# Performance work log

Measured on AMD Instinct MI355X. Metric: run time of the kernel, lower is better.

## Reference

```python
"""Two-layer hybrid streaming-encoder trunk with parallel head groups (Hymba-style).

Each layer is a single mixer sub-layer with DeepNorm post-normalisation and adaLN
conditioning:
    shift, scale, gate = Linear(silu(c))
    h  = x * (1 + scale) + shift
    p  = h @ W_in                       (one combined projection, columns split among groups)
    yA = PoolMix(a) * silu(gA)          multi-scale trailing-mean pooling, 4 channel groups
    yB = u * (W_s LN(v) + b) * silu(gB) chunked spatial gating, 4 heads, 128-position blocks
    yC = StickBreak(q, k, v) * silu(gC) stick-breaking attention, 8 heads
    x  = LayerNorm(alpha * x + gate * concat(yA, yB, yC) @ W_out)
Inputs:  x (BATCH, SEQ, D_MODEL), c (BATCH, D_MODEL), per-layer weights stacked on DEPTH.
Output:  (BATCH, SEQ, D_MODEL).
"""
import jax, jax.numpy as jnp
from jax import lax
import numpy as np

D_MODEL = 1024
BATCH = 32
SEQ = 2048
DEPTH = 2

CHUNK = 64
HEAD_DIM = 64
POOL_WIDTH = D_MODEL // 4
POOL_WINDOWS = (2, 4, 8, 16)
POOL_GROUPS = len(POOL_WINDOWS)
POOL_GROUP_DIM = POOL_WIDTH // POOL_GROUPS
SGU_WIDTH = D_MODEL // 4
SGU_HEADS = SGU_WIDTH // HEAD_DIM
SGU_BLOCK = 2 * CHUNK
SB_WIDTH = D_MODEL - POOL_WIDTH - SGU_WIDTH
SB_HEADS = SB_WIDTH // HEAD_DIM
ATTN_BLOCK = 2 * CHUNK
IN_WIDTHS = (POOL_WIDTH, POOL_WIDTH,
             SGU_WIDTH, SGU_WIDTH, SGU_WIDTH,
             SB_WIDTH, SB_WIDTH, SB_WIDTH, SB_WIDTH)
IN_WIDTH = sum(IN_WIDTHS)
DN_ALPHA = (2 * DEPTH) ** 0.25
DN_BETA = (8 * DEPTH) ** -0.25
LN_EPS = 1e-5


def _layer_norm(x, g, b):
    xf = x.astype(jnp.float32)
    mu = jnp.mean(xf, axis=-1, keepdims=True)
    var = jnp.mean(jnp.square(xf - mu), axis=-1, keepdims=True)
    y = (xf - mu) * lax.rsqrt(var + LN_EPS)
    return (y * g.astype(jnp.float32) + b.astype(jnp.float32)).astype(x.dtype)


def _pool_mixer(a, w, scale):
    """a: (B,S,POOL_WIDTH). Trailing mean over window w_g minus the token, per-group linear, per-channel scale."""
    B, S, _ = a.shape
    af = a.astype(jnp.float32)
    cs = jnp.cumsum(af, axis=1)
    pos = jnp.arange(S)
    means = []
    for g, win in enumerate(POOL_WINDOWS):
        csg = cs[..., g * POOL_GROUP_DIM:(g + 1) * POOL_GROUP_DIM]
        lag = jnp.pad(csg, ((0, 0), (win, 0), (0, 0)))[:, :S]
        cnt = jnp.minimum(pos + 1, win).astype(jnp.float32)[None, :, None]
        means.append((csg - lag) / cnt)
    mean = jnp.stack(means, axis=2)
    d = (mean - af.reshape(B, S, POOL_GROUPS, POOL_GROUP_DIM)).astype(a.dtype)
    y = jnp.einsum('bsgc,gcd->bsgd', d, w).reshape(B, S, POOL_WIDTH)
    return y * scale


def _spatial_gating(u, v, ln_g, ln_b, w_s, b_s):
    """u, v: (B,S,SGU_WIDTH). u * (W_s LN(v) + b) inside 128-position blocks, chunk-causal mask."""
    B, S, _ = u.shape
    v = _layer_norm(v, ln_g, ln_b)
    t = jnp.arange(SGU_BLOCK)
    mask = (t[None, :] // CHUNK) <= (t[:, None] // CHUNK)
    w = jnp.where(mask[None], w_s, 0.0)
    vb = v.reshape(B, S // SGU_BLOCK, SGU_BLOCK, SGU_HEADS, HEAD_DIM)
    mixed = jnp.einsum('hts,bnshd->bnthd', w, vb) + b_s.T[None, None, :, :, None]
    return u * mixed.reshape(B, S, SGU_WIDTH)


def _stick_breaking(q, k, v):
    """q,k,v: (B,S,SB_WIDTH). A[t,s] = beta[t,s] * prod_{s<j<t}(1-beta[t,j]), s<t, no softmax."""
    B, S, _ = q.shape
    q = q.reshape(B, S, SB_HEADS, HEAD_DIM).transpose(0, 2, 1, 3)
    k = k.reshape(B, S, SB_HEADS, HEAD_DIM).transpose(0, 2, 1, 3)
    v = v.reshape(B, S, SB_HEADS, HEAD_DIM).transpose(0, 2, 1, 3)
    inv_sqrt_d = HEAD_DIM ** -0.5
    outs = []
    for i in range(S // ATTN_BLOCK):
        start = i * ATTN_BLOCK
        end = start + ATTN_BLOCK
        qb = q[:, :, start:end]
        kb = k[:, :, :end]
        vb = v[:, :, :end]
        z = jnp.einsum('bhtd,bhsd->bhts', qb, kb).astype(jnp.float32) * inv_sqrt_d
        tpos = start + jnp.arange(ATTN_BLOCK)
        spos = jnp.arange(end)
        mask = spos[None, :] < tpos[:, None]
        log_beta = jax.nn.log_sigmoid(z)
        log_1m_beta = jnp.where(mask, log_beta - z, 0.0)
        later = lax.cumsum(log_1m_beta, axis=3, reverse=True) - log_1m_beta
        a = jnp.where(mask, jnp.exp(log_beta + later), 0.0)
        outs.append(jnp.einsum('bhts,bhsd->bhtd', a.astype(v.dtype), vb))
    o = jnp.concatenate(outs, axis=2)
    return o.transpose(0, 2, 1, 3).reshape(B, S, SB_WIDTH)


def setup_inputs(seed: int = 0) -> dict:
    key = jax.random.key(seed)
    ks = jax.random.split(key, 16)
    f32 = jnp.float32
    nrm = lambda k, shape, s: jax.random.normal(k, shape, f32) * s
    x = jax.random.normal(ks[0], (BATCH, SEQ, D_MODEL), f32)
    c = jax.random.normal(ks[1], (BATCH, D_MODEL), f32)
    w_in = nrm(ks[2], (DEPTH, D_MODEL, IN_WIDTH), D_MODEL ** -0.5)
    pool_w = nrm(ks[3], (DEPTH, POOL_GROUPS, POOL_GROUP_DIM, POOL_GROUP_DIM), POOL_GROUP_DIM ** -0.5)
    pool_scale = 1.0 + nrm(ks[4], (DEPTH, POOL_WIDTH), 0.05)
    sgu_ln_g = 1.0 + nrm(ks[5], (DEPTH, SGU_WIDTH), 0.02)
    sgu_ln_b = nrm(ks[6], (DEPTH, SGU_WIDTH), 0.02)
    sgu_w = nrm(ks[7], (DEPTH, SGU_HEADS, SGU_BLOCK, SGU_BLOCK), SGU_BLOCK ** -0.5)
    sgu_b = 1.0 + nrm(ks[8], (DEPTH, SGU_HEADS, SGU_BLOCK), 0.02)
    w_out = nrm(ks[9], (DEPTH, D_MODEL, D_MODEL), DN_BETA * D_MODEL ** -0.5)
    ada_w = nrm(ks[10], (DEPTH, D_MODEL, 3 * D_MODEL), D_MODEL ** -0.5)
    ada_b = nrm(ks[11], (DEPTH, 3 * D_MODEL), 0.02)
    ln_g = 1.0 + nrm(ks[12], (DEPTH, D_MODEL), 0.02)
    ln_b = nrm(ks[13], (DEPTH, D_MODEL), 0.02)
    return {"x": x, "c": c, "w_in": w_in, "pool_w": pool_w, "pool_scale": pool_scale,
            "sgu_ln_g": sgu_ln_g, "sgu_ln_b": sgu_ln_b, "sgu_w": sgu_w, "sgu_b": sgu_b,
            "w_out": w_out, "ada_w": ada_w, "ada_b": ada_b, "ln_g": ln_g, "ln_b": ln_b}


def reference(x, c, w_in, pool_w, pool_scale, sgu_ln_g, sgu_ln_b, sgu_w, sgu_b,
              w_out, ada_w, ada_b, ln_g, ln_b):
    splits = list(np.cumsum(IN_WIDTHS)[:-1])
    for l in range(DEPTH):
        mod = jax.nn.silu(c) @ ada_w[l] + ada_b[l]
        shift, scale, gate = jnp.split(mod, 3, axis=-1)
        h = x * (1.0 + scale[:, None, :]) + shift[:, None, :]
        p = h @ w_in[l]
        a, g_a, u, v_sg, g_b, q, k, v_sb, g_c = jnp.split(p, splits, axis=-1)
        y_a = _pool_mixer(a, pool_w[l], pool_scale[l]) * jax.nn.silu(g_a)
        y_b = _spatial_gating(u, v_sg, sgu_ln_g[l], sgu_ln_b[l], sgu_w[l], sgu_b[l]) * jax.nn.silu(g_b)
        y_c = _stick_breaking(q, k, v_sb) * jax.nn.silu(g_c)
        y = jnp.concatenate([y_a, y_b, y_c], axis=-1) @ w_out[l]
        x = _layer_norm(DN_ALPHA * x + gate[:, None, :] * y, ln_g[l], ln_b[l])
    return x
```

## Files before the change

kernel.hip:

```cpp
#include <hip/hip_runtime.h>
#include <hip/hip_cooperative_groups.h>
#include <cstdio>
#include <cstdint>
namespace cg = cooperative_groups;
__device__ __forceinline__ int launder_v(int x) { asm volatile("" : "+v"(x)); return x; }
__device__ __forceinline__ int launder_s(int x) { asm volatile("" : "+s"(x)); return x; }
namespace pg8 {
#define PG8_LAS __attribute__((address_space(3)))
typedef unsigned short bf16_t;
typedef short bf16x8 __attribute__((ext_vector_type(8)));
typedef float f32x4 __attribute__((ext_vector_type(4)));
typedef unsigned u32x4 __attribute__((ext_vector_type(4)));
constexpr int BM = 256, BK = 64, HALF = 128, HTB = HALF * BK * 2  , STAGE_BYTES = 8 * HTB, NXCD = 8, WGM = 8;

__host__ __device__ __forceinline__ int lds_byte(int r, int c) { const int st = (r >> 4) * 2 + (c >> 5), rr = r & 15, cc = c & 31, ob = rr * 64 + cc * 2; return st * 1024 + (ob ^ (((ob >> 9) & 1) << 5)); }
__host__ __device__ __forceinline__ void stage_rc(int b, int& R, int& C) { const int st = b / 1024, sb = b % 1024, swz = sb ^ (((sb >> 9) & 1) << 5); R = (st >> 1) * 16 + swz / 64; C = (st & 1) * 32 + (swz % 64) / 2; }
__host__ __device__ __forceinline__ int perm32(int rho) { const int n = rho >> 4, i = rho & 15; return 8 * (i >> 2) + 4 * n + (i & 3); }

struct Unit { int pm, pn; };
struct Gemm { const bf16_t* A; const bf16_t* Bt; int M, N, K; };

struct StaticOrder {
    int nM, nN, nwg, G, c;
    __host__ __device__ void init(int M, int N, int G_, int c_) { nM = M / BM; nN = N / BM; nwg = nM * nN; G = G_; c = c_; }
// ... 285 lines not shown
    LDS_WAIT();
}

DI void phase0(const Params& P, LAS unsigned char* lds, int tid, int lane, int wave) {
    tid = launder_v(tid); lane = launder_v(lane); wave = launder_s(wave);
    bf16_t* win_t = (bf16_t*)(P.ws + WS_WIN); bf16_t* wout_t = (bf16_t*)(P.ws + WS_WOUT); float* mod = (float*)(P.ws + WS_MOD);
    for (int i = blockIdx.x * NTHREADS + tid; i < DEPTH * 4 * 128 * 128 / 8; i += gridDim.x * NTHREADS) {
        const f32x4 w0 = *(const f32x4*)(P.sgu_w + (size_t)i * 8), w1 = *(const f32x4*)(P.sgu_w + (size_t)i * 8 + 4);
        u32x4 o; o.x = pk2(w0[0], w0[1]); o.y = pk2(w0[2], w0[3]); o.z = pk2(w1[0], w1[1]); o.w = pk2(w1[2], w1[3]);
        *(u32x4*)(P.ws + WS_SGW + (size_t)i * 16) = o;
    }
    {
        LAS float* scr = (LAS float*)(lds + wave * 16384);
        const int gw = blockIdx.x * NWAVES + wave, NGW = gridDim.x * NWAVES;
        constexpr int I_IN = (D / 64) * (NIN / 32), I_OUT = (D / 64) * (D / 32);
        for (int it = gw; it < DEPTH * (I_IN + I_OUT); it += NGW) {
            const int l = it / (I_IN + I_OUT); int r = it % (I_IN + I_OUT);
            if (r < I_IN) transpose_item(P.w_in + (size_t)l * D * NIN, D, NIN, win_t + (size_t)l * NIN * D, scr, r, lane);
            else transpose_item(P.w_out + (size_t)l * D * D, D, D, wout_t + (size_t)l * D * D, scr, r - I_IN, lane);
        }
    }
    __syncthreads();
    LAS float* sc = (LAS float*)lds;
    for (int item = blockIdx.x; item < DEPTH * 96; item += gridDim.x) {
        const int l = item / 96, j0 = (item % 96) * 32;
        for (int e = tid; e < BATCH * D; e += NTHREADS) { const int b = e >> 10, k = e & 1023; sc[k * 32 + b] = silu_f(P.c[e]); }
        __syncthreads();
        const int j = tid & 31, ks = tid >> 5;
        float acc[32];
#pragma unroll
        for (int b = 0; b < 32; ++b) acc[b] = 0.f;
        const float* wp = P.ada_w + ((size_t)l * D + ks * 64) * 3072 + j0 + j;
#pragma unroll 2
        for (int kk = 0; kk < 64; ++kk) {
            const float w = wp[(size_t)kk * 3072];
            const LAS f32x4* s4 = (const LAS f32x4*)(sc + (ks * 64 + kk) * 32);
#pragma unroll
            for (int q = 0; q < 8; ++q) { const f32x4 v = s4[q]; acc[4 * q] += v[0] * w; acc[4 * q + 1] += v[1] * w; acc[4 * q + 2] += v[2] * w; acc[4 * q + 3] += v[3] * w; }
        }
        __syncthreads();
        LAS float* red = (LAS float*)lds;
#pragma unroll
        for (int b = 0; b < 32; ++b) red[(ks * 32 + b) * 32 + j] = acc[b];
        __syncthreads();
#pragma unroll
        for (int o2 = 0; o2 < 2; ++o2) {
            const int o = tid + o2 * NTHREADS, b = o >> 5, jj = o & 31;
            float s = P.ada_b[l * 3072 + j0 + jj];
#pragma unroll
            for (int q = 0; q < 16; ++q) s += red[(q * 32 + b) * 32 + jj];
            mod[((size_t)l * BATCH + b) * 3072 + j0 + jj] = s;
        }
        __syncthreads();
    }
}

template <int MODE>
DI void row_pass(const Params& P, int lane, int wave) {
    lane = launder_v(lane); wave = launder_s(wave);
    const int gw = blockIdx.x * NWAVES + wave, NGW = gridDim.x * NWAVES;
    const float* mod = (const float*)(P.ws + WS_MOD) + (MODE == 1 ? (size_t)BATCH * 3072 : 0);
    const float* pstat = (const float*)(P.ws + WS_PSTAT);
    float* rstat = (float*)(P.ws + WS_RSTAT);
    bf16_t* hb = (bf16_t*)(P.ws + WS_HB);
    const bf16_t* rsrc = (const bf16_t*)(P.ws + (MODE == 1 ? WS_R0 : WS_R1));
    const float* lg = P.ln_g + (MODE == 2 ? D : 0); const float* lb = P.ln_b + (MODE == 2 ? D : 0);
    constexpr int RU = 4;
    for (int row0 = gw * RU; row0 < MTOK; row0 += NGW * RU) {
        f32x4 v[RU][2][2];
        if (MODE == 0) {
#pragma unroll
            for (int u = 0; u < RU; ++u)
#pragma unroll
                for (int j = 0; j < 2; ++j) { const float* xp = P.x + (size_t)(row0 + u) * D + 8 * lane + 512 * j; v[u][j][0] = *(const f32x4*)xp; v[u][j][1] = *(const f32x4*)(xp + 4); }
        } else {
            u32x4 raw[RU][2];
#pragma unroll
            for (int u = 0; u < RU; ++u)
#pragma unroll
                for (int j = 0; j < 2; ++j) raw[u][j] = *(const u32x4*)(rsrc + (size_t)(row0 + u) * D + 8 * lane + 512 * j);
#pragma unroll
            for (int u = 0; u < RU; ++u)
#pragma unroll
                for (int j = 0; j < 2; ++j) {
                    v[u][j][0] = (f32x4){bflo(raw[u][j].x), bfhi(raw[u][j].x), bflo(raw[u][j].y), bfhi(raw[u][j].y)};
                    v[u][j][1] = (f32x4){bflo(raw[u][j].z), bfhi(raw[u][j].z), bflo(raw[u][j].w), bfhi(raw[u][j].w)};
                }
        }
        float mean[RU], rstd[RU];
#pragma unroll
        for (int u = 0; u < RU; ++u) { mean[u] = 0.f; rstd[u] = 1.f; }
        if (MODE != 0) {
            const f32x2_t st = *(const f32x2_t*)(pstat + ((size_t)(row0 + (lane >> 4)) * 16 + (lane & 15)) * 2);
            float s = st.x, ss = st.y;
#pragma unroll
            for (int o = 1; o < 16; o <<= 1) { s += __shfl_xor(s, o); ss += __shfl_xor(ss, o); }
            const float m = s * (1.f / D); const float var = fmaxf(ss * (1.f / D) - m * m, 0.f); const float rs = 1.f / sqrtf(var + LN_EPS);
            if (MODE == 1 && (lane & 15) == 0) { f32x2_t o = {m, rs}; *(f32x2_t*)(rstat + (size_t)(row0 + (lane >> 4)) * 2) = o; }
#pragma unroll
            for (int u = 0; u < RU; ++u) { mean[u] = __shfl(m, 16 * u); rstd[u] = __shfl(rs, 16 * u); }
        }
        const int b = row0 >> 11;
#pragma unroll
        for (int j = 0; j < 2; ++j)
#pragma unroll
            for (int q = 0; q < 2; ++q) {
                const int col = 8 * lane + 512 * j + 4 * q;
                f32x4 g = {1.f, 1.f, 1.f, 1.f}, bb = {0.f, 0.f, 0.f, 0.f}, sh = bb, scl = bb;
                if (MODE != 0) { g = *(const f32x4*)(lg + col); bb = *(const f32x4*)(lb + col); }
                if (MODE != 2) { sh = *(const f32x4*)(mod + (size_t)b * 3072 + col); scl = *(const f32x4*)(mod + (size_t)b * 3072 + 1024 + col); }
#pragma unroll
                for (int u = 0; u < RU; ++u) {
                    f32x4 w = v[u][j][q];
                    if (MODE != 0) w = (w - mean[u]) * rstd[u] * g + bb;
                    if (MODE == 2) *(f32x4*)(P.out + (size_t)(row0 + u) * D + col) = w;
                    else v[u][j][q] = w * (scl + 1.f) + sh;
                }
            }
        if (MODE != 2) {
#pragma unroll
            for (int u = 0; u < RU; ++u)
#pragma unroll
                for (int j = 0; j < 2; ++j) {
                    const f32x4 a = v[u][j][0], c = v[u][j][1];
                    u32x4 o; o.x = pk2(a[0], a[1]); o.y = pk2(a[2], a[3]); o.z = pk2(c[0], c[1]); o.w = pk2(c[2], c[3]);
                    *(u32x4*)(hb + (size_t)(row0 + u) * D + 8 * lane + 512 * j) = o;
                }
        }
    }
}

constexpr int VT_PITCH = 272;
constexpr int SG_OST = 36;
DI int vt_off(int ch) { return ch * VT_PITCH + (ch >> 6) * 32; }
DI void sgu_unit(const Params& P, int l, int unit, LAS unsigned char* lds, int tid, int lane, int wave) {
    const bf16_t* p = (const bf16_t*)(P.ws + WS_P); bf16_t* Y = (bf16_t*)(P.ws + WS_Y);
    const int tok0 = unit * 128;
    {
        const int s = tid >> 2, qd = tid & 3;
        const bf16_t* vp = p + (size_t)(tok0 + s) * NP + C_VS + qd * 64;
        u32x4 raw[8];
#pragma unroll
        for (int c = 0; c < 8; ++c) raw[c] = *(const u32x4*)(vp + 8 * c);
        float sm = 0.f, sq = 0.f;
#pragma unroll
        for (int c = 0; c < 8; ++c) {
            const float a0 = bflo(raw[c].x), a1 = bfhi(raw[c].x), a2 = bflo(raw[c].y), a3 = bfhi(raw[c].y), a4 = bflo(raw[c].z), a5 = bfhi(raw[c].z), a6 = bflo(raw[c].w), a7 = bfhi(raw[c].w);
            sm += ((a0 + a1) + (a2 + a3)) + ((a4 + a5) + (a6 + a7));
            sq += ((a0 * a0 + a1 * a1) + (a2 * a2 + a3 * a3)) + ((a4 * a4 + a5 * a5) + (a6 * a6 + a7 * a7));
        }
        sm += __shfl_xor(sm, 1); sq += __shfl_xor(sq, 1);
        sm += __shfl_xor(sm, 2); sq += __shfl_xor(sq, 2);
        const float mean = sm * (1.f / 256.f);
        const float var = fmaxf(sq * (1.f / 256.f) - mean * mean, 0.f);
        const float rstd = 1.f / sqrtf(var + LN_EPS);
        const float* gp = P.sgu_ln_g + l * 256 + qd * 64; const float* bp = P.sgu_ln_b + l * 256 + qd * 64;
        LAS bf16_t* vt = (LAS bf16_t*)(lds + vt_off(qd * 64) + s * 2);
#pragma unroll
        for (int c = 0; c < 8; ++c) {
            const f32x4 g0 = *(const f32x4*)(gp + 8 * c), g1 = *(const f32x4*)(gp + 8 * c + 4), b0 = *(const f32x4*)(bp + 8 * c), b1 = *(const f32x4*)(bp + 8 * c + 4);
            const float a[8] = {bflo(raw[c].x), bfhi(raw[c].x), bflo(raw[c].y), bfhi(raw[c].y), bflo(raw[c].z), bfhi(raw[c].z), bflo(raw[c].w), bfhi(raw[c].w)};
#pragma unroll
            for (int e = 0; e < 8; ++e) {
                const float gg = e < 4 ? g0[e & 3] : g1[e & 3], bb = e < 4 ? b0[e & 3] : b1[e & 3];
                vt[(8 * c + e) * (VT_PITCH / 2)] = (bf16_t)(pk2((a[e] - mean) * rstd * gg + bb, 0.f) & 0xffffu);
            }
        }
    }
    const int h = wave & 3, dblk = wave >> 2, r = lane & 31, hh = lane >> 5;
    const int ch = h * 64 + 32 * dblk + r;
    const bf16_t* wb = (const bf16_t*)(P.ws + WS_SGW) + ((size_t)(l * 4 + h) * 128 + r) * 128 + 8 * hh;
    bf16x8 af[24];
#pragma unroll
    for (int ks = 0; ks < 4; ++ks)
#pragma unroll
        for (int tb = 0; tb < 4; ++tb) af[ks * 4 + tb] = *(const bf16x8*)(wb + (size_t)(32 * tb) * 128 + 16 * ks);
#pragma unroll
    for (int ks = 4; ks < 8; ++ks)
#pragma unroll
        for (int tb = 2; tb < 4; ++tb) af[16 + (ks - 4) * 2 + (tb - 2)] = *(const bf16x8*)(wb + (size_t)(32 * tb) * 128 + 16 * ks);
    __syncthreads();
    f32x16 acc[4];
#pragma unroll
    for (int tb = 0; tb < 4; ++tb)
#pragma unroll
        for (int i = 0; i < 16; ++i) acc[tb][i] = 0.f;
#pragma unroll
    for (int ks = 0; ks < 8; ++ks) {
        const bf16x8 bfrag = *(const LAS bf16x8*)(lds + vt_off(ch) + (16 * ks + 8 * hh) * 2);
#pragma unroll
        for (int tb = (ks < 4 ? 0 : 2); tb < 4; ++tb)
            acc[tb] = MFMA32(ks < 4 ? af[ks * 4 + tb] : af[16 + (ks - 4) * 2 + (tb - 2)], bfrag, acc[tb]);
    }
    const int erow = lane >> 2, edc = lane & 3;
    const size_t ecol = (size_t)h * 64 + 32 * dblk + edc * 8;
    u32x4 uu[8], gg[8];
#pragma unroll
    for (int k = 0; k < 8; ++k) {
        const size_t tok = (size_t)(tok0 + erow + 16 * k);
        uu[k] = *(const u32x4*)(p + tok * NP + C_U + ecol); gg[k] = *(const u32x4*)(p + tok * NP + C_GB + ecol);
    }
    __syncthreads();
    LAS float* ost = (LAS float*)(lds + wave * (64 * SG_OST * 4));
    const float* sb = P.sgu_b + (l * 4 + h) * 128;
#pragma unroll
    for (int half = 0; half < 2; ++half) {
#pragma unroll
        for (int tb2 = 0; tb2 < 2; ++tb2)
#pragma unroll
            for (int i = 0; i < 16; ++i) ost[(32 * tb2 + crow(i, hh)) * SG_OST + r] = acc[2 * half + tb2][i];
#pragma unroll
        for (int it = 0; it < 4; ++it) {
            const int k = 4 * half + it, t = erow + 16 * k;
            const LAS float* op = ost + (erow + 16 * it) * SG_OST + edc * 8;
            const f32x4 a = *(const LAS f32x4*)op, b = *(const LAS f32x4*)(op + 4);
            const float bias = sb[t];
            const u32x4 u = uu[k], g = gg[k];
            u32x4 w;
            w.x = pk2(bflo(u.x) * (a[0] + bias) * silu_f(bflo(g.x)), bfhi(u.x) * (a[1] + bias) * silu_f(bfhi(g.x)));
            w.y = pk2(bflo(u.y) * (a[2] + bias) * silu_f(bflo(g.y)), bfhi(u.y) * (a[3] + bias) * silu_f(bfhi(g.y)));
            w.z = pk2(bflo(u.z) * (b[0] + bias) * silu_f(bflo(g.z)), bfhi(u.z) * (b[1] + bias) * silu_f(bfhi(g.z)));
            w.w = pk2(bflo(u.w) * (b[2] + bias) * silu_f(bflo(g.w)), bfhi(u.w) * (b[3] + bias) * silu_f(bfhi(g.w)));
            *(u32x4*)(Y + (size_t)(tok0 + t) * D + 256 + ecol) = w;
        }
    }
    __syncthreads();
}

typedef short v4i16_t __attribute__((ext_vector_type(4)));
DI v4i16_t lds_tr16(const LAS unsigned char* p) { return __builtin_amdgcn_ds_read_tr16_b64_v4i16((LAS v4i16_t*)p); }
constexpr int OST_PITCH = 68;
DI void tile_epilogue(const f32x16& o0, const f32x16& o1, LAS float* ost, int lane, const bf16_t* grow  , bf16_t* yrow, const float* colscale) {
    const int r = lane & 31, hh = lane >> 5;
#pragma unroll
    for (int i = 0; i < 16; ++i) { ost[crow(i, hh) * OST_PITCH + r] = o0[i]; ost[crow(i, hh) * OST_PITCH + 32 + r] = o1[i]; }
#pragma unroll
    for (int it = 0; it < 4; ++it) {
        const int c = lane + 64 * it, q = c >> 3, dc = c & 7;
        const u32x4 g = *(const u32x4*)(grow + (size_t)q * NP + dc * 8);
        const f32x4 a = *(const LAS f32x4*)(ost + q * OST_PITCH + dc * 8), b = *(const LAS f32x4*)(ost + q * OST_PITCH + dc * 8 + 4);
        f32x4 s0 = {1.f, 1.f, 1.f, 1.f}, s1 = s0;
        if (colscale) { s0 = *(const f32x4*)(colscale + dc * 8); s1 = *(const f32x4*)(colscale + dc * 8 + 4); }
        u32x4 w;
        w.x = pk2(a[0] * s0[0] * silu_f(bflo(g.x)), a[1] * s0[1] * silu_f(bfhi(g.x)));
        w.y = pk2(a[2] * s0[2] * silu_f(bflo(g.y)), a[3] * s0[3] * silu_f(bfhi(g.y)));
        w.z = pk2(b[0] * s1[0] * silu_f(bflo(g.z)), b[1] * s1[1] * silu_f(bfhi(g.z)));
        w.w = pk2(b[2] * s1[2] * silu_f(bflo(g.w)), b[3] * s1[3] * silu_f(bfhi(g.w)));
        *(u32x4*)(yrow + (size_t)q * D + dc * 8) = w;
    }
}

constexpr int PA_PITCH = 144;
DI void pool_wave(const Params& P, int l, int gw, int NGW, int lane, LAS unsigned char* wl) {
    const bf16_t* p = (const bf16_t*)(P.ws + WS_P); bf16_t* Y = (bf16_t*)(P.ws + WS_Y);
    const int g = gw & 3, r = lane & 31, hh = lane >> 5;
    const int win = 2 << g;
    LAS float* ost = (LAS float*)(wl + 7168);
    bf16x8 bw[4][2];
#pragma unroll
    for (int s = 0; s < 4; ++s)
#pragma unroll
        for (int db = 0; db < 2; ++db) {
            const float* wp = P.pool_w + ((size_t)(l * 4 + g) * 64 + 16 * s + 8 * hh) * 64 + 32 * db + r;
            u32x4 a; a.x = pk2(wp[0], wp[64]); a.y = pk2(wp[128], wp[192]); a.z = pk2(wp[256], wp[320]); a.w = pk2(wp[384], wp[448]);
            bw[s][db] = __builtin_bit_cast(bf16x8, a);
        }
    for (int tile = gw >> 2; tile < MTOK / 32; tile += NGW >> 2) {
        const int tok0 = tile * 32, pos0 = tok0 & (SEQ - 1), pos = pos0 + r;
#pragma unroll
        for (int it = 0; it < 6; ++it) {
            const int c = lane + 64 * it, row = c >> 3, dc = c & 7;
            u32x4 v = {0u, 0u, 0u, 0u};
            if (row >= 16 || pos0 != 0) v = *(const u32x4*)(p + (size_t)(tok0 - 16 + row) * NP + C_A + g * 64 + dc * 8);
            *(LAS u32x4*)(wl + row * PA_PITCH + dc * 16) = v;
        }
        const int cnt = (pos + 1 < win) ? pos + 1 : win;
        const float inv = 1.f / (float)cnt;
        f32x16 acc0, acc1;
#pragma unroll
        for (int i = 0; i < 16; ++i) { acc0[i] = 0.f; acc1[i] = 0.f; }
#pragma unroll
        for (int s = 0; s < 4; ++s) {
            const LAS unsigned char* base = wl + (16 + r) * PA_PITCH + (16 * s + 8 * hh) * 2;
            const u32x4 own = *(const LAS u32x4*)base;
            float sum[8];
            sum[0] = bflo(own.x); sum[1] = bfhi(own.x); sum[2] = bflo(own.y); sum[3] = bfhi(own.y); sum[4] = bflo(own.z); sum[5] = bfhi(own.z); sum[6] = bflo(own.w); sum[7] = bfhi(own.w);
            for (int j = 1; j < win; ++j) {
                const u32x4 v = *(const LAS u32x4*)(base - j * PA_PITCH);
                sum[0] += bflo(v.x); sum[1] += bfhi(v.x); sum[2] += bflo(v.y); sum[3] += bfhi(v.y); sum[4] += bflo(v.z); sum[5] += bfhi(v.z); sum[6] += bflo(v.w); sum[7] += bfhi(v.w);
            }
            u32x4 a;
            a.x = pk2(sum[0] * inv - bflo(own.x), sum[1] * inv - bfhi(own.x)); a.y = pk2(sum[2] * inv - bflo(own.y), sum[3] * inv - bfhi(own.y));
            a.z = pk2(sum[4] * inv - bflo(own.z), sum[5] * inv - bfhi(own.z)); a.w = pk2(sum[6] * inv - bflo(own.w), sum[7] * inv - bfhi(own.w));
            const bf16x8 af = __builtin_bit_cast(bf16x8, a);
            acc0 = MFMA32(af, bw[s][0], acc0);
            acc1 = MFMA32(af, bw[s][1], acc1);
        }
        tile_epilogue(acc0, acc1, ost, lane, p + (size_t)tok0 * NP + C_GA + g * 64, Y + (size_t)tok0 * D + g * 64, P.pool_scale + l * 256 + g * 64);
    }
}

constexpr int KT_PITCH = 144;
constexpr int VT_OFF = 32 * KT_PITCH;
DI void attn_wave(const Params& P, int gw, int NGW, int lane, LAS unsigned char* wl) {
    const bf16_t* p = (const bf16_t*)(P.ws + WS_P); bf16_t* Y = (bf16_t*)(P.ws + WS_Y);
    constexpr int NU = BATCH * 8 * 64;
    const int r = lane & 31, hh = lane >> 5;
    LAS float* ost = (LAS float*)wl;
    const int klds = (lane >> 3) * KT_PITCH + (lane & 7) * 16;
    const int vlds = VT_OFF + ((lane & 7) >> 2) * 2048 + (lane >> 3) * 64 + (lane & 3) * 16;
    const int frd = r * KT_PITCH + hh * 16;
    const int trbase = VT_OFF + (4 * hh + ((lane & 15) >> 2)) * 64 + ((lane >> 4) & 1) * 32 + (lane & 3) * 8;
    const float CZ = 0.125f * LOG2E;
    const bool xmap = (gridDim.x == 256);
    const int xlw = (int)(blockIdx.x >> 3) * 8 + (gw & 7), xbase = (int)(blockIdx.x & 7) * 32 + (xlw >> 6);
    int round = 0;
    int unit = xmap ? ((xbase << 6) | (xlw & 63)) : gw;
    if (unit >= NU) return;
    const bf16_t* qb = (const bf16_t*)(P.ws + WS_QKV); const bf16_t* kbuf = qb + QKV_ONE; const bf16_t* vbuf = qb + 2 * QKV_ONE;
    size_t pairoff = (size_t)(unit >> 6) * QKV_PAIR + (size_t)lane * 8;
    size_t goff = ((size_t)(unit >> 9) * SEQ + (lane >> 3)) * NP + C_GC + ((unit >> 6) & 7) * 64 + (lane & 7) * 8;
    u32x4 qv[4], gt[4], kn[4], vn[4];
    {
        const size_t o = pairoff + (size_t)(unit & 63) * 2048;
#pragma unroll
        for (int it = 0; it < 4; ++it) qv[it] = *(const u32x4*)(qb + o + it * 512);
#pragma unroll
        for (int it = 0; it < 4; ++it) kn[it] = *(const u32x4*)(kbuf + o + it * 512);
#pragma unroll
        for (int it = 0; it < 4; ++it) vn[it] = *(const u32x4*)(vbuf + o + it * 512);
#pragma unroll
        for (int it = 0; it < 4; ++it) gt[it] = *(const u32x4*)(p + goff + (size_t)((unit & 63) * 32 + it * 8) * NP);
    }
    for (;;) {
        const int qt = unit & 63, h = (unit >> 6) & 7, b = unit >> 9;
        const size_t tokb = (size_t)b * SEQ;
        const bf16_t* kp0 = kbuf + pairoff; const bf16_t* vp0 = vbuf + pairoff;
        bf16x8 qf[4];
#pragma unroll
        for (int it = 0; it < 4; ++it) *(LAS u32x4*)(wl + klds + it * 8 * KT_PITCH) = qv[it];
#pragma unroll
        for (int s = 0; s < 4; ++s) qf[s] = *(const LAS bf16x8*)(wl + frd + s * 32);
        f32x16 o0, o1;
#pragma unroll
        for (int i = 0; i < 16; ++i) { o0[i] = 0.f; o1[i] = 0.f; }
        float carry = 0.f;
        for (int kb = qt; kb >= 0; --kb) {
#pragma unroll
            for (int it = 0; it < 4; ++it) *(LAS u32x4*)(wl + klds + it * 8 * KT_PITCH) = kn[it];
#pragma unroll
            for (int it = 0; it < 4; ++it) *(LAS u32x4*)(wl + vlds + it * 512) = vn[it];
            if (kb > 0) {
                const size_t o = (size_t)(kb - 1) * 2048;
#pragma unroll
                for (int it = 0; it < 4; ++it) kn[it] = *(const u32x4*)(kp0 + o + it * 512);
#pragma unroll
                for (int it = 0; it < 4; ++it) vn[it] = *(const u32x4*)(vp0 + o + it * 512);
            }
            f32x16 z;
#pragma unroll
            for (int i = 0; i < 16; ++i) z[i] = 0.f;
#pragma unroll
            for (int s = 0; s < 4; ++s) { const bf16x8 kf = *(const LAS bf16x8*)(wl + frd + s * 32); z = MFMA32(kf, qf[s], z); }
            float l1m[16], lbv[16];
#pragma unroll
            for (int i = 0; i < 16; ++i) {
                const float t = z[i] * CZ;
                const float e = __builtin_amdgcn_exp2f(-fabsf(t));
                const float sp = fmaxf(t, 0.f) + __builtin_amdgcn_logf(1.f + e);
                l1m[i] = -sp; lbv[i] = t - sp;
            }
            if (kb == qt) {
#pragma unroll
                for (int i = 0; i < 16; ++i) if (crow(i, hh) >= r) { l1m[i] = 0.f; lbv[i] = -__builtin_inff(); }
            }
            float gs[4], og[4];
#pragma unroll
            for (int q = 0; q < 4; ++q) { gs[q] = (l1m[4 * q] + l1m[4 * q + 1]) + (l1m[4 * q + 2] + l1m[4 * q + 3]); og[q] = swap32(gs[q], hh); }
            float suf = carry;
            float a[16];
#pragma unroll
            for (int q = 3; q >= 0; --q) {
                float lat = suf + (hh == 0 ? og[q] : 0.f);
                a[4 * q + 3] = __builtin_amdgcn_exp2f(lbv[4 * q + 3] + lat); lat += l1m[4 * q + 3];
                a[4 * q + 2] = __builtin_amdgcn_exp2f(lbv[4 * q + 2] + lat); lat += l1m[4 * q + 2];
                a[4 * q + 1] = __builtin_amdgcn_exp2f(lbv[4 * q + 1] + lat); lat += l1m[4 * q + 1];
                a[4 * q] = __builtin_amdgcn_exp2f(lbv[4 * q] + lat);
                suf += gs[q] + og[q];
            }
            carry = suf;
            u32x4 pa0, pa1;
            pa0.x = pk2(a[0], a[1]); pa0.y = pk2(a[2], a[3]); pa0.z = pk2(a[4], a[5]); pa0.w = pk2(a[6], a[7]);
            pa1.x = pk2(a[8], a[9]); pa1.y = pk2(a[10], a[11]); pa1.z = pk2(a[12], a[13]); pa1.w = pk2(a[14], a[15]);
            bf16x8 vf[2][2];
#pragma unroll
            for (int s = 0; s < 2; ++s)
#pragma unroll
                for (int db = 0; db < 2; ++db) {
                    const v4i16_t lo = lds_tr16(wl + trbase + db * 2048 + (16 * s) * 64), hi = lds_tr16(wl + trbase + db * 2048 + (16 * s + 8) * 64);
                    vf[s][db] = __builtin_shufflevector(lo, hi, 0, 1, 2, 3, 4, 5, 6, 7);
                }
            o0 = MFMA32(__builtin_bit_cast(bf16x8, pa0), vf[0][0], o0);
            o0 = MFMA32(__builtin_bit_cast(bf16x8, pa1), vf[1][0], o0);
            o1 = MFMA32(__builtin_bit_cast(bf16x8, pa0), vf[0][1], o1);
            o1 = MFMA32(__builtin_bit_cast(bf16x8, pa1), vf[1][1], o1);
            if (__ballot(carry > -160.f) == 0ull) break;
        }
        ++round;
        const int nxt = xmap ? (((xbase + 4 * round) << 6) | (xlw & 63)) : unit + NGW;
        const bool has_next = xmap ? (round < 8) : (nxt < NU);
        size_t pairoff_n = pairoff, goff_n = goff;
        if (has_next) {
            pairoff_n = (size_t)(nxt >> 6) * QKV_PAIR + (size_t)lane * 8;
            goff_n = ((size_t)(nxt >> 9) * SEQ + (lane >> 3)) * NP + C_GC + ((nxt >> 6) & 7) * 64 + (lane & 7) * 8;
            const size_t o = pairoff_n + (size_t)(nxt & 63) * 2048;
#pragma unroll
            for (int it = 0; it < 4; ++it) qv[it] = *(const u32x4*)(qb + o + it * 512);
#pragma unroll
            for (int it = 0; it < 4; ++it) kn[it] = *(const u32x4*)(kbuf + o + it * 512);
#pragma unroll
            for (int it = 0; it < 4; ++it) vn[it] = *(const u32x4*)(vbuf + o + it * 512);
        }
#pragma unroll
        for (int i = 0; i < 16; ++i) { ost[crow(i, hh) * OST_PITCH + r] = o0[i]; ost[crow(i, hh) * OST_PITCH + 32 + r] = o1[i]; }
        bf16_t* yp0 = Y + (tokb + qt * 32 + (lane >> 3)) * D + 512 + h * 64 + (lane & 7) * 8;
#pragma unroll
        for (int it = 0; it < 4; ++it) {
            const LAS float* op = ost + ((lane >> 3) + 8 * it) * OST_PITCH + (lane & 7) * 8;
            const f32x4 a = *(const LAS f32x4*)op, bq = *(const LAS f32x4*)(op + 4);
            const u32x4 g = gt[it];
            u32x4 w;
            w.x = pk2(a[0] * silu_f(bflo(g.x)), a[1] * silu_f(bfhi(g.x)));
            w.y = pk2(a[2] * silu_f(bflo(g.y)), a[3] * silu_f(bfhi(g.y)));
            w.z = pk2(bq[0] * silu_f(bflo(g.z)), bq[1] * silu_f(bfhi(g.z)));
            w.w = pk2(bq[2] * silu_f(bflo(g.w)), bq[3] * silu_f(bfhi(g.w)));
            *(u32x4*)(yp0 + (size_t)it * 8 * D) = w;
        }
        if (!has_next) break;
        {
#pragma unroll
            for (int it = 0; it < 4; ++it) gt[it] = *(const u32x4*)(p + goff_n + (size_t)((nxt & 63) * 32 + it * 8) * NP);
        }
        unit = nxt; pairoff = pairoff_n; goff = goff_n;
    }
}

DI void mixers(const Params& P, int l, LAS unsigned char* lds, int lane, int wave) {
    lane = launder_v(lane); wave = launder_s(wave);
    const int gw = blockIdx.x * NWAVES + wave, NGW = gridDim.x * NWAVES;
#ifndef MXMASK
#define MXMASK 7
#endif
    for (int rep = 0; rep < ((DUP & 4) ? 2 : 1); ++rep)
    if (MXMASK & 1) for (int unit = blockIdx.x; unit < BATCH * 16; unit += gridDim.x) sgu_unit(P, l, unit, lds, launder_v(threadIdx.x), lane, wave);
    for (int rep = 0; rep < ((DUP & 8) ? 2 : 1); ++rep)
    if (MXMASK & 2) pool_wave(P, l, gw, NGW, lane, lds + wave * 16384);
    for (int rep = 0; rep < ((DUP & 16) ? 2 : 1); ++rep)
    if (MXMASK & 4) attn_wave(P, gw, NGW, lane, lds + wave * 16384);
}

__global__ void __launch_bounds__(NTHREADS, 2) fwd_mega(Params P) {
    extern __shared__ __attribute__((aligned(16))) unsigned char lds_raw[];
    LAS unsigned char* lds = (LAS unsigned char*)lds_raw;
    cg::grid_group grid = cg::this_grid();
    const int tid = threadIdx.x, lane = tid & 63, wave = __builtin_amdgcn_readfirstlane(tid >> 6);
    const int lo = P.ph_lo, hi = P.ph_hi;
#ifndef PHMASK
#define PHMASK 0x3ff
#endif
#define IN(k) (((PHMASK >> (k)) & 1) && lo <= (k) && (k) < hi)
#define SEAM(k) do { if (IN(k) && IN((k) + 1)) grid.sync(); } while (0)
    bf16_t* hb = (bf16_t*)(P.ws + WS_HB); bf16_t* pbuf = (bf16_t*)(P.ws + WS_P); bf16_t* ybuf = (bf16_t*)(P.ws + WS_Y);
    const bf16_t* win_t = (const bf16_t*)(P.ws + WS_WIN); const bf16_t* wout_t = (const bf16_t*)(P.ws + WS_WOUT);
    const float* mod = (const float*)(P.ws + WS_MOD);

    if (IN(0)) for (int rep = 0; rep < ((DUP & 64) ? 2 : 1); ++rep) phase0(P, lds, tid, lane, wave);
    SEAM(0);
    if (IN(1)) for (int rep = 0; rep < ((DUP & 32) ? 2 : 1); ++rep) row_pass<0>(P, lane, wave);
    SEAM(1);
#pragma unroll 1
    for (int l = 0; l < DEPTH; ++l) {
        const int pb = 2 + 4 * l;
        if (IN(pb)) for (int rep = 0; rep < ((DUP & 1) ? 2 : 1); ++rep) {
            pg8::Gemm g{hb, win_t + (size_t)l * NIN * D, MTOK, NIN, D}; pg8::StaticOrder S; S.init(MTOK, NIN, (int)gridDim.x, (int)blockIdx.x);
            EpiP E{pbuf, (bf16_t*)(P.ws + WS_QKV)};
            pg8::gemm_phase<EpiP, pg8::StaticOrder, true, true>(lds, g, S, E);
        }
        SEAM(pb);
        if (IN(pb + 1)) mixers(P, l, lds, lane, wave);
        SEAM(pb + 1);
        if (IN(pb + 2)) for (int rep = 0; rep < ((DUP & 2) ? 2 : 1); ++rep) {
            pg8::Gemm g{ybuf, wout_t + (size_t)l * D * D, MTOK, D, D}; pg8::StaticOrder S; S.init(MTOK, D, (int)gridDim.x, (int)blockIdx.x);
            EpiRes E{P.x, l == 0 ? nullptr : (const bf16_t*)(P.ws + WS_R0), (const float*)(P.ws + WS_RSTAT), P.ln_g, P.ln_b,
                     mod + (size_t)l * BATCH * 3072 + 2048, (bf16_t*)(P.ws + (l == 0 ? WS_R0 : WS_R1)), (float*)(P.ws + WS_PSTAT)};
            pg8::gemm_phase<EpiRes, pg8::StaticOrder, true, true>(lds, g, S, E);
        }
        SEAM(pb + 2);
        if (IN(pb + 3)) { if (l == 0) { for (int rep = 0; rep < ((DUP & 32) ? 2 : 1); ++rep) row_pass<1>(P, lane, wave); } else row_pass<2>(P, lane, wave); }
        SEAM(pb + 3);
    }
#undef IN
#undef SEAM
}

#ifndef N_LAUNCH_PER_PHASE
#define N_LAUNCH_PER_PHASE 0
#endif
extern "C" void kernel_launch(void* const* d_in, const int* in_sizes, int n_in, void* d_out, int out_size, void* d_ws, size_t ws_size, hipStream_t stream) {
    static int grid = 0;
    if (grid == 0) {
        if (n_in != 14 || out_size != MTOK * D || ws_size < WS_END) { fprintf(stderr, "kernel_launch: unexpected shapes (n_in %d out %d ws %zu need %zu)\n", n_in, out_size, ws_size, (size_t)WS_END); grid = -1; return; }
        int dev = 0, cus = 0, per_cu = 0;
        hipGetDevice(&dev);
        hipDeviceGetAttribute(&cus, hipDeviceAttributeMultiprocessorCount, dev);
        if (hipFuncSetAttribute((const void*)fwd_mega, hipFuncAttributeMaxDynamicSharedMemorySize, LDS_BYTES) != hipSuccess) { fprintf(stderr, "kernel_launch: hipFuncSetAttribute failed\n"); grid = -1; return; }
        if (hipOccupancyMaxActiveBlocksPerMultiprocessor(&per_cu, (const void*)fwd_mega, NTHREADS, LDS_BYTES) != hipSuccess || per_cu < 1) { fprintf(stderr, "kernel_launch: occupancy query says %d\n", per_cu); per_cu = 1; }
        (void)hipGetLastError();
        grid = cus * 1;
        if (grid != 256) fprintf(stderr, "kernel_launch: note: grid %d\n", grid);
    }
    if (grid < 0) return;
    Params p{};
    p.x = (const float*)d_in[0]; p.c = (const float*)d_in[1]; p.w_in = (const float*)d_in[2]; p.pool_w = (const float*)d_in[3]; p.pool_scale = (const float*)d_in[4];
    p.sgu_ln_g = (const float*)d_in[5]; p.sgu_ln_b = (const float*)d_in[6]; p.sgu_w = (const float*)d_in[7]; p.sgu_b = (const float*)d_in[8]; p.w_out = (const float*)d_in[9];
    p.ada_w = (const float*)d_in[10]; p.ada_b = (const float*)d_in[11]; p.ln_g = (const float*)d_in[12]; p.ln_b = (const float*)d_in[13];
    p.out = (float*)d_out; p.ws = (unsigned char*)d_ws;
#if N_LAUNCH_PER_PHASE
    for (int ph = 0; ph < 10; ++ph) {
        p.ph_lo = ph; p.ph_hi = ph + 1;
        hipLaunchKernelGGL(fwd_mega, dim3(grid), dim3(NTHREADS), LDS_BYTES, stream, p);
    }
#else
    p.ph_lo = 0; p.ph_hi = 10;
    void* args[] = {&p};
    hipError_t e = hipLaunchCooperativeKernel((const void*)fwd_mega, dim3(grid), dim3(NTHREADS), args, LDS_BYTES, stream);
    if (e != hipSuccess) fprintf(stderr, "kernel_launch: cooperative launch failed: %s (grid %d)\n", hipGetErrorString(e), grid);
#endif
}
```

Before: 2.305 ms.

## Process two adjacent query tiles per wave sharing K/V staging in stick-breaking attention

```diff
diff --git a/kernel.hip b/kernel.hip
--- a/kernel.hip
+++ b/kernel.hip
@@ -611,50 +611,119 @@
 
 constexpr int KT_PITCH = 144;
 constexpr int VT_OFF = 32 * KT_PITCH;
+DI bool attn_tile(const bf16x8 (&qf)[4], f32x16& o0, f32x16& o1, float& carry, bool diag, LAS unsigned char* wl, int frd, int trbase, int r, int hh) {
+    const float CZ = 0.125f * LOG2E;
+    f32x16 z;
+#pragma unroll
+    for (int i = 0; i < 16; ++i) z[i] = 0.f;
+#pragma unroll
+    for (int s = 0; s < 4; ++s) { const bf16x8 kf = *(const LAS bf16x8*)(wl + frd + s * 32); z = MFMA32(kf, qf[s], z); }
+    float l1m[16], lbv[16];
+#pragma unroll
+    for (int i = 0; i < 16; ++i) {
+        const float t = z[i] * CZ;
+        const float e = __builtin_amdgcn_exp2f(-fabsf(t));
+        const float sp = fmaxf(t, 0.f) + __builtin_amdgcn_logf(1.f + e);
+        l1m[i] = -sp; lbv[i] = t - sp;
+    }
+    if (diag) {
+#pragma unroll
+        for (int i = 0; i < 16; ++i) if (crow(i, hh) >= r) { l1m[i] = 0.f; lbv[i] = -__builtin_inff(); }
+    }
+    float gs[4], og[4];
+#pragma unroll
+    for (int q = 0; q < 4; ++q) { gs[q] = (l1m[4 * q] + l1m[4 * q + 1]) + (l1m[4 * q + 2] + l1m[4 * q + 3]); og[q] = swap32(gs[q], hh); }
+    float suf = carry;
+    float a[16];
+#pragma unroll
+    for (int q = 3; q >= 0; --q) {
+        float lat = suf + (hh == 0 ? og[q] : 0.f);
+        a[4 * q + 3] = __builtin_amdgcn_exp2f(lbv[4 * q + 3] + lat); lat += l1m[4 * q + 3];
+        a[4 * q + 2] = __builtin_amdgcn_exp2f(lbv[4 * q + 2] + lat); lat += l1m[4 * q + 2];
+        a[4 * q + 1] = __builtin_amdgcn_exp2f(lbv[4 * q + 1] + lat); lat += l1m[4 * q + 1];
+        a[4 * q] = __builtin_amdgcn_exp2f(lbv[4 * q] + lat);
+        suf += gs[q] + og[q];
+    }
+    carry = suf;
+    u32x4 pa0, pa1;
+    pa0.x = pk2(a[0], a[1]); pa0.y = pk2(a[2], a[3]); pa0.z = pk2(a[4], a[5]); pa0.w = pk2(a[6], a[7]);
+    pa1.x = pk2(a[8], a[9]); pa1.y = pk2(a[10], a[11]); pa1.z = pk2(a[12], a[13]); pa1.w = pk2(a[14], a[15]);
+    bf16x8 vf[2][2];
+#pragma unroll
+    for (int s = 0; s < 2; ++s)
+#pragma unroll
+        for (int db = 0; db < 2; ++db) {
+            const v4i16_t lo = lds_tr16(wl + trbase + db * 2048 + (16 * s) * 64), hi = lds_tr16(wl + trbase + db * 2048 + (16 * s + 8) * 64);
+            vf[s][db] = __builtin_shufflevector(lo, hi, 0, 1, 2, 3, 4, 5, 6, 7);
+        }
+    o0 = MFMA32(__builtin_bit_cast(bf16x8, pa0), vf[0][0], o0);
+    o0 = MFMA32(__builtin_bit_cast(bf16x8, pa1), vf[1][0], o0);
+    o1 = MFMA32(__builtin_bit_cast(bf16x8, pa0), vf[0][1], o1);
+    o1 = MFMA32(__builtin_bit_cast(bf16x8, pa1), vf[1][1], o1);
+    return __ballot(carry > -160.f) == 0ull;
+}
+DI void attn_store(const f32x16& o0, const f32x16& o1, LAS float* ost, int lane, const bf16_t* gp  , bf16_t* yp  ) {
+    const int r = lane & 31, hh = lane >> 5;
+    u32x4 gt[4];
+#pragma unroll
+    for (int it = 0; it < 4; ++it) gt[it] = *(const u32x4*)(gp + (size_t)it * 8 * NP);
+#pragma unroll
+    for (int i = 0; i < 16; ++i) { ost[crow(i, hh) * OST_PITCH + r] = o0[i]; ost[crow(i, hh) * OST_PITCH + 32 + r] = o1[i]; }
+#pragma unroll
+    for (int it = 0; it < 4; ++it) {
+        const LAS float* op = ost + ((lane >> 3) + 8 * it) * OST_PITCH + (lane & 7) * 8;
+        const f32x4 a = *(const LAS f32x4*)op, bq = *(const LAS f32x4*)(op + 4);
+        const u32x4 g = gt[it];
+        u32x4 w;
+        w.x = pk2(a[0] * silu_f(bflo(g.x)), a[1] * silu_f(bfhi(g.x)));
+        w.y = pk2(a[2] * silu_f(bflo(g.y)), a[3] * silu_f(bfhi(g.y)));
+        w.z = pk2(bq[0] * silu_f(bflo(g.z)), bq[1] * silu_f(bfhi(g.z)));
+        w.w = pk2(bq[2] * silu_f(bflo(g.w)), bq[3] * silu_f(bfhi(g.w)));
+        *(u32x4*)(yp + (size_t)it * 8 * D) = w;
+    }
+}
 DI void attn_wave(const Params& P, int gw, int NGW, int lane, LAS unsigned char* wl) {
     const bf16_t* p = (const bf16_t*)(P.ws + WS_P); bf16_t* Y = (bf16_t*)(P.ws + WS_Y);
-    constexpr int NU = BATCH * 8 * 64;
+    constexpr int NU = BATCH * 8 * 32;
     const int r = lane & 31, hh = lane >> 5;
     LAS float* ost = (LAS float*)wl;
     const int klds = (lane >> 3) * KT_PITCH + (lane & 7) * 16;
     const int vlds = VT_OFF + ((lane & 7) >> 2) * 2048 + (lane >> 3) * 64 + (lane & 3) * 16;
     const int frd = r * KT_PITCH + hh * 16;
     const int trbase = VT_OFF + (4 * hh + ((lane & 15) >> 2)) * 64 + ((lane >> 4) & 1) * 32 + (lane & 3) * 8;
-    const float CZ = 0.125f * LOG2E;
-    const bool xmap = (gridDim.x == 256);
-    const int xlw = (int)(blockIdx.x >> 3) * 8 + (gw & 7), xbase = (int)(blockIdx.x & 7) * 32 + (xlw >> 6);
-    int round = 0;
-    int unit = xmap ? ((xbase << 6) | (xlw & 63)) : gw;
-    if (unit >= NU) return;
     const bf16_t* qb = (const bf16_t*)(P.ws + WS_QKV); const bf16_t* kbuf = qb + QKV_ONE; const bf16_t* vbuf = qb + 2 * QKV_ONE;
-    size_t pairoff = (size_t)(unit >> 6) * QKV_PAIR + (size_t)lane * 8;
-    size_t goff = ((size_t)(unit >> 9) * SEQ + (lane >> 3)) * NP + C_GC + ((unit >> 6) & 7) * 64 + (lane & 7) * 8;
-    u32x4 qv[4], gt[4], kn[4], vn[4];
-    {
-        const size_t o = pairoff + (size_t)(unit & 63) * 2048;
-#pragma unroll
-        for (int it = 0; it < 4; ++it) qv[it] = *(const u32x4*)(qb + o + it * 512);
-#pragma unroll
-        for (int it = 0; it < 4; ++it) kn[it] = *(const u32x4*)(kbuf + o + it * 512);
-#pragma unroll
-        for (int it = 0; it < 4; ++it) vn[it] = *(const u32x4*)(vbuf + o + it * 512);
-#pragma unroll
-        for (int it = 0; it < 4; ++it) gt[it] = *(const u32x4*)(p + goff + (size_t)((unit & 63) * 32 + it * 8) * NP);
-    }
-    for (;;) {
-        const int qt = unit & 63, h = (unit >> 6) & 7, b = unit >> 9;
-        const size_t tokb = (size_t)b * SEQ;
+    for (int unit = gw; unit < NU; unit += NGW) {
+        const int j = unit & 31, pair = unit >> 5, h = pair & 7, b = pair >> 3;
+        const size_t pairoff = (size_t)pair * QKV_PAIR + (size_t)lane * 8;
         const bf16_t* kp0 = kbuf + pairoff; const bf16_t* vp0 = vbuf + pairoff;
-        bf16x8 qf[4];
-#pragma unroll
-        for (int it = 0; it < 4; ++it) *(LAS u32x4*)(wl + klds + it * 8 * KT_PITCH) = qv[it];
-#pragma unroll
-        for (int s = 0; s < 4; ++s) qf[s] = *(const LAS bf16x8*)(wl + frd + s * 32);
-        f32x16 o0, o1;
-#pragma unroll
-        for (int i = 0; i < 16; ++i) { o0[i] = 0.f; o1[i] = 0.f; }
-        float carry = 0.f;
-        for (int kb = qt; kb >= 0; --kb) {
+        const int qtB = 2 * j + 1, qtA = 2 * j;
+        u32x4 kn[4], vn[4];
+        bf16x8 qfA[4], qfB[4];
+        {
+            u32x4 qa[4], qv[4];
+#pragma unroll
+            for (int it = 0; it < 4; ++it) qa[it] = *(const u32x4*)(qb + pairoff + (size_t)qtA * 2048 + it * 512);
+#pragma unroll
+            for (int it = 0; it < 4; ++it) qv[it] = *(const u32x4*)(qb + pairoff + (size_t)qtB * 2048 + it * 512);
+#pragma unroll
+            for (int it = 0; it < 4; ++it) kn[it] = *(const u32x4*)(kp0 + (size_t)qtB * 2048 + it * 512);
+#pragma unroll
+            for (int it = 0; it < 4; ++it) vn[it] = *(const u32x4*)(vp0 + (size_t)qtB * 2048 + it * 512);
+#pragma unroll
+            for (int it = 0; it < 4; ++it) *(LAS u32x4*)(wl + klds + it * 8 * KT_PITCH) = qa[it];
+#pragma unroll
+            for (int s = 0; s < 4; ++s) qfA[s] = *(const LAS bf16x8*)(wl + frd + s * 32);
+#pragma unroll
+            for (int it = 0; it < 4; ++it) *(LAS u32x4*)(wl + klds + it * 8 * KT_PITCH) = qv[it];
+#pragma unroll
+            for (int s = 0; s < 4; ++s) qfB[s] = *(const LAS bf16x8*)(wl + frd + s * 32);
+        }
+        f32x16 oA0, oA1, oB0, oB1;
+#pragma unroll
+        for (int i = 0; i < 16; ++i) { oA0[i] = 0.f; oA1[i] = 0.f; oB0[i] = 0.f; oB1[i] = 0.f; }
+        float carryA = 0.f, carryB = 0.f;
+        bool doneA = false, doneB = false;
+        for (int kb = qtB; kb >= 0; --kb) {
 #pragma unroll
             for (int it = 0; it < 4; ++it) *(LAS u32x4*)(wl + klds + it * 8 * KT_PITCH) = kn[it];
 #pragma unroll
@@ -666,91 +735,15 @@
 #pragma unroll
                 for (int it = 0; it < 4; ++it) vn[it] = *(const u32x4*)(vp0 + o + it * 512);
             }
-            f32x16 z;
-#pragma unroll
-            for (int i = 0; i < 16; ++i) z[i] = 0.f;
-#pragma unroll
-            for (int s = 0; s < 4; ++s) { const bf16x8 kf = *(const LAS bf16x8*)(wl + frd + s * 32); z = MFMA32(kf, qf[s], z); }
-            float l1m[16], lbv[16];
-#pragma unroll
-            for (int i = 0; i < 16; ++i) {
-                const float t = z[i] * CZ;
-                const float e = __builtin_amdgcn_exp2f(-fabsf(t));
-                const float sp = fmaxf(t, 0.f) + __builtin_amdgcn_logf(1.f + e);
-                l1m[i] = -sp; lbv[i] = t - sp;
-            }
-            if (kb == qt) {
-#pragma unroll
-                for (int i = 0; i < 16; ++i) if (crow(i, hh) >= r) { l1m[i] = 0.f; lbv[i] = -__builtin_inff(); }
-            }
-            float gs[4], og[4];
-#pragma unroll
-            for (int q = 0; q < 4; ++q) { gs[q] = (l1m[4 * q] + l1m[4 * q + 1]) + (l1m[4 * q + 2] + l1m[4 * q + 3]); og[q] = swap32(gs[q], hh); }
-            float suf = carry;
-            float a[16];
-#pragma unroll
-            for (int q = 3; q >= 0; --q) {
-                float lat = suf + (hh == 0 ? og[q] : 0.f);
-                a[4 * q + 3] = __builtin_amdgcn_exp2f(lbv[4 * q + 3] + lat); lat += l1m[4 * q + 3];
-                a[4 * q + 2] = __builtin_amdgcn_exp2f(lbv[4 * q + 2] + lat); lat += l1m[4 * q + 2];
-                a[4 * q + 1] = __builtin_amdgcn_exp2f(lbv[4 * q + 1] + lat); lat += l1m[4 * q + 1];
-                a[4 * q] = __builtin_amdgcn_exp2f(lbv[4 * q] + lat);
-                suf += gs[q] + og[q];
-            }
-            carry = suf;
-            u32x4 pa0, pa1;
-            pa0.x = pk2(a[0], a[1]); pa0.y = pk2(a[2], a[3]); pa0.z = pk2(a[4], a[5]); pa0.w = pk2(a[6], a[7]);
-            pa1.x = pk2(a[8], a[9]); pa1.y = pk2(a[10], a[11]); pa1.z = pk2(a[12], a[13]); pa1.w = pk2(a[14], a[15]);
-            bf16x8 vf[2][2];
-#pragma unroll
-            for (int s = 0; s < 2; ++s)
-#pragma unroll
-                for (int db = 0; db < 2; ++db) {
-                    const v4i16_t lo = lds_tr16(wl + trbase + db * 2048 + (16 * s) * 64), hi = lds_tr16(wl + trbase + db * 2048 + (16 * s + 8) * 64);
-                    vf[s][db] = __builtin_shufflevector(lo, hi, 0, 1, 2, 3, 4, 5, 6, 7);
-                }
-            o0 = MFMA32(__builtin_bit_cast(bf16x8, pa0), vf[0][0], o0);
-            o0 = MFMA32(__builtin_bit_cast(bf16x8, pa1), vf[1][0], o0);
-            o1 = MFMA32(__builtin_bit_cast(bf16x8, pa0), vf[0][1], o1);
-            o1 = MFMA32(__builtin_bit_cast(bf16x8, pa1), vf[1][1], o1);
-            if (__ballot(carry > -160.f) == 0ull) break;
-        }
-        ++round;
-        const int nxt = xmap ? (((xbase + 4 * round) << 6) | (xlw & 63)) : unit + NGW;
-        const bool has_next = xmap ? (round < 8) : (nxt < NU);
-        size_t pairoff_n = pairoff, goff_n = goff;
-        if (has_next) {
-            pairoff_n = (size_t)(nxt >> 6) * QKV_PAIR + (size_t)lane * 8;
-            goff_n = ((size_t)(nxt >> 9) * SEQ + (lane >> 3)) * NP + C_GC + ((nxt >> 6) & 7) * 64 + (lane & 7) * 8;
-            const size_t o = pairoff_n + (size_t)(nxt & 63) * 2048;
-#pragma unroll
-            for (int it = 0; it < 4; ++it) qv[it] = *(const u32x4*)(qb + o + it * 512);
-#pragma unroll
-            for (int it = 0; it < 4; ++it) kn[it] = *(const u32x4*)(kbuf + o + it * 512);
-#pragma unroll
-            for (int it = 0; it < 4; ++it) vn[it] = *(const u32x4*)(vbuf + o + it * 512);
-        }
-#pragma unroll
-        for (int i = 0; i < 16; ++i) { ost[crow(i, hh) * OST_PITCH + r] = o0[i]; ost[crow(i, hh) * OST_PITCH + 32 + r] = o1[i]; }
-        bf16_t* yp0 = Y + (tokb + qt * 32 + (lane >> 3)) * D + 512 + h * 64 + (lane & 7) * 8;
-#pragma unroll
-        for (int it = 0; it < 4; ++it) {
-            const LAS float* op = ost + ((lane >> 3) + 8 * it) * OST_PITCH + (lane & 7) * 8;
-            const f32x4 a = *(const LAS f32x4*)op, bq = *(const LAS f32x4*)(op + 4);
-            const u32x4 g = gt[it];
-            u32x4 w;
-            w.x = pk2(a[0] * silu_f(bflo(g.x)), a[1] * silu_f(bfhi(g.x)));
-            w.y = pk2(a[2] * silu_f(bflo(g.y)), a[3] * silu_f(bfhi(g.y)));
-            w.z = pk2(bq[0] * silu_f(bflo(g.z)), bq[1] * silu_f(bfhi(g.z)));
-            w.w = pk2(bq[2] * silu_f(bflo(g.w)), bq[3] * silu_f(bfhi(g.w)));
-            *(u32x4*)(yp0 + (size_t)it * 8 * D) = w;
-        }
-        if (!has_next) break;
-        {
-#pragma unroll
-            for (int it = 0; it < 4; ++it) gt[it] = *(const u32x4*)(p + goff_n + (size_t)((nxt & 63) * 32 + it * 8) * NP);
-        }
-        unit = nxt; pairoff = pairoff_n; goff = goff_n;
+            if (!doneB) doneB = attn_tile(qfB, oB0, oB1, carryB, kb == qtB, wl, frd, trbase, r, hh);
+            if (kb <= qtA && !doneA) doneA = attn_tile(qfA, oA0, oA1, carryA, kb == qtA, wl, frd, trbase, r, hh);
+            if (doneA && doneB) break;
+        }
+        const size_t tokb = (size_t)b * SEQ;
+        const bf16_t* gp = p + (tokb + qtA * 32 + (lane >> 3)) * NP + C_GC + h * 64 + (lane & 7) * 8;
+        bf16_t* yp = Y + (tokb + qtA * 32 + (lane >> 3)) * D + 512 + h * 64 + (lane & 7) * 8;
+        attn_store(oA0, oA1, ost, lane, gp, yp);
+        attn_store(oB0, oB1, ost, lane, gp + (size_t)32 * NP, yp + (size_t)32 * D);
     }
 }
 
```

Result: faster. 2.238 ms (-2.9%).
